# Performance work log

Hardware: AMD Instinct MI355X
Metric: run time of the kernel (lower is better)

Reference implementation:

```python
"""Hybrid Griffin-style decoder trunk: DEPTH layers, each = (adaLN-modulated pre-RMSNorm ->
parallel RG-LRU branch + stick-breaking attention branch, merged by per-channel sigmoid gates,
one output projection) followed by (adaLN-modulated pre-RMSNorm -> gated MLP with causal
depthwise conv between up-projection and activation).

Inputs:  x (BATCH, SEQ, D_MODEL) float32, c (BATCH, D_MODEL) float32, per-layer parameters
         stacked along a leading DEPTH axis.
Output:  (BATCH, SEQ, D_MODEL)
"""
import math
import jax, jax.numpy as jnp
from jax import lax
import numpy as np

D_MODEL = 1024
BATCH = 4
SEQ = 8192
DEPTH = 2

D_RNN = D_MODEL
RNN_HEADS = 8
RNN_BLOCK = D_RNN // RNN_HEADS
RNN_CONV = 4
RG_C = 8.0
ATT_HEADS = 8
HEAD_DIM = 128
ATT_WIDTH = ATT_HEADS * HEAD_DIM
Q_BLOCK = 128
D_FF = 3 * D_MODEL
FFN_CONV = 3
EPS = 1e-6
IN_SPLITS = (D_RNN, D_RNN, ATT_WIDTH, ATT_WIDTH, ATT_WIDTH, D_MODEL, D_MODEL)
D_IN = sum(IN_SPLITS)


def rmsnorm(x, g):
    x32 = x.astype(jnp.float32)
    y = x32 * lax.rsqrt(jnp.mean(x32 * x32, axis=-1, keepdims=True) + EPS)
    return (y * g.astype(jnp.float32)).astype(x.dtype)


def causal_dwconv(x, w, b):
    k_w = w.shape[0]
    s = x.shape[1]
    xp = jnp.pad(x, ((0, 0), (k_w - 1, 0), (0, 0)))
    out = b + w[0] * xp[:, 0:s]
    for k in range(1, k_w):
        out = out + w[k] * xp[:, k:k + s]
    return out


def rg_lru(x, wa, ba, wx, bx, lam):
    b_, s_, c_ = x.shape
    xh = x.reshape(b_, s_, RNN_HEADS, RNN_BLOCK)
    r = jax.nn.sigmoid(jnp.einsum('bshi,hij->bshj', xh, wa).reshape(b_, s_, c_) + ba)
    i = jax.nn.sigmoid(jnp.einsum('bshi,hij->bshj', xh, wx).reshape(b_, s_, c_) + bx)
    log_a = -RG_C * r.astype(jnp.float32) * jax.nn.softplus(-lam.astype(jnp.float32))
    a = jnp.exp(log_a)
    mult = jnp.sqrt(-jnp.expm1(2.0 * log_a))
    u = mult * (i * x).astype(jnp.float32)

    def step(h, inp):
        a_t, u_t = inp
        h = a_t * h + u_t
        return h, h

    h0 = jnp.zeros((b_, c_), jnp.float32)
    _, hs = lax.scan(step, h0, (jnp.swapaxes(a, 0, 1), jnp.swapaxes(u, 0, 1)))
    return jnp.swapaxes(hs, 0, 1).astype(x.dtype)


def head_rmsnorm(x, g):
    return rmsnorm(x, g)


def stick_breaking_attention(q, k, v):
    b_, s_, h_, d_ = q.shape
    nb = s_ // Q_BLOCK
    scale = 1.0 / math.sqrt(d_)
    kh = jnp.transpose(k, (0, 2, 1, 3))
    vh = jnp.transpose(v, (0, 2, 1, 3))
    qb = jnp.transpose(q.reshape(b_, nb, Q_BLOCK, h_, d_), (1, 0, 3, 2, 4))
    key_pos = jnp.arange(s_)

    def one_block(args):
        q_blk, blk = args
        q_pos = blk * Q_BLOCK + jnp.arange(Q_BLOCK)
        mask = key_pos[None, :] < q_pos[:, None]
        z = jnp.einsum('bhqd,bhkd->bhqk', q_blk, kh).astype(jnp.float32) * scale
        log_beta = jax.nn.log_sigmoid(z)
        log_1mb = jnp.where(mask, log_beta - z, 0.0)
        suffix = lax.cumsum(log_1mb, axis=3, reverse=True) - log_1mb
        attn = jnp.where(mask, jnp.exp(log_beta + suffix), 0.0)
        return jnp.einsum('bhqk,bhkd->bhqd', attn.astype(v.dtype), vh)

    out = lax.map(one_block, (qb, jnp.arange(nb)))
    return jnp.transpose(out, (1, 0, 3, 2, 4)).reshape(b_, s_, h_ * d_)


def setup_inputs(seed: int = 0) -> dict:
    key = jax.random.key(seed)
    ks = jax.random.split(key, 24)
    n = jax.random.normal
    L, D = DEPTH, D_MODEL
    u = jax.random.uniform(ks[10], (L, D_RNN), minval=0.9, maxval=0.999)
    a0 = u ** (1.0 / RG_C)
    lam = jnp.log(a0) - jnp.log1p(-a0)
    return {
        "x": n(ks[0], (BATCH, SEQ, D), jnp.float32),
        "c": n(ks[1], (BATCH, D), jnp.float32),
        "ada_w": n(ks[2], (L, D, 6 * D), jnp.float32) * (0.5 * D ** -0.5),
        "ada_b": n(ks[3], (L, 6 * D), jnp.float32) * 0.01,
        "norm1_g": 1.0 + 0.05 * n(ks[4], (L, D), jnp.float32),
        "w_in": n(ks[5], (L, D, D_IN), jnp.float32) * D ** -0.5,
        "conv_w": n(ks[6], (L, RNN_CONV, D_RNN), jnp.float32) * RNN_CONV ** -0.5,
        "conv_b": n(ks[7], (L, D_RNN), jnp.float32) * 0.01,
        "rg_wa": n(ks[8], (L, RNN_HEADS, RNN_BLOCK, RNN_BLOCK), jnp.float32) * RNN_BLOCK ** -0.5,
        "rg_ba": n(ks[9], (L, D_RNN), jnp.float32) * 0.01,
        "rg_wx": n(ks[11], (L, RNN_HEADS, RNN_BLOCK, RNN_BLOCK), jnp.float32) * RNN_BLOCK ** -0.5,
        "rg_bx": n(ks[12], (L, D_RNN), jnp.float32) * 0.01,
        "rg_lambda": lam.astype(jnp.float32),
        "q_norm_g": 1.0 + 0.05 * n(ks[13], (L, HEAD_DIM), jnp.float32),
        "k_norm_g": 1.0 + 0.05 * n(ks[14], (L, HEAD_DIM), jnp.float32),
        "w_out": n(ks[15], (L, D, D), jnp.float32) * D ** -0.5,
        "norm2_g": 1.0 + 0.05 * n(ks[16], (L, D), jnp.float32),
        "ffn_up": n(ks[17], (L, D, 2 * D_FF), jnp.float32) * D ** -0.5,
        "ffn_conv_w": n(ks[18], (L, FFN_CONV, 2 * D_FF), jnp.float32) * FFN_CONV ** -0.5,
        "ffn_conv_b": n(ks[19], (L, 2 * D_FF), jnp.float32) * 0.01,
        "ffn_down": n(ks[20], (L, D_FF, D), jnp.float32) * D_FF ** -0.5,
    }


def reference(x, c, ada_w, ada_b, norm1_g, w_in, conv_w, conv_b, rg_wa, rg_ba, rg_wx, rg_bx,
              rg_lambda, q_norm_g, k_norm_g, w_out, norm2_g, ffn_up, ffn_conv_w, ffn_conv_b,
              ffn_down):
    b_, s_, d_ = x.shape
    cuts = np.cumsum(IN_SPLITS)[:-1].tolist()
    for l in range(DEPTH):
        mod = c @ ada_w[l] + ada_b[l]
        sh1, sc1, gt1, sh2, sc2, gt2 = [m[:, None, :] for m in jnp.split(mod, 6, axis=-1)]

        h = rmsnorm(x, norm1_g[l]) * (1.0 + sc1) + sh1
        p = h @ w_in[l]
        xr, yr, q, k, v, ga, gb = jnp.split(p, cuts, axis=-1)

        xr = causal_dwconv(xr, conv_w[l], conv_b[l])
        y_a = rg_lru(xr, rg_wa[l], rg_ba[l], rg_wx[l], rg_bx[l], rg_lambda[l]) * jax.nn.gelu(yr)

        q = head_rmsnorm(q.reshape(b_, s_, ATT_HEADS, HEAD_DIM), q_norm_g[l])
        k = head_rmsnorm(k.reshape(b_, s_, ATT_HEADS, HEAD_DIM), k_norm_g[l])
        v = v.reshape(b_, s_, ATT_HEADS, HEAD_DIM)
        y_b = stick_breaking_attention(q, k, v)

        mix = jax.nn.sigmoid(ga) * y_a + jax.nn.sigmoid(gb) * y_b
        x = x + gt1 * (mix @ w_out[l])

        h2 = rmsnorm(x, norm2_g[l]) * (1.0 + sc2) + sh2
        up = causal_dwconv(h2 @ ffn_up[l], ffn_conv_w[l], ffn_conv_b[l])
        g_ff, v_ff = jnp.split(up, 2, axis=-1)
        x = x + gt2 * ((jax.nn.gelu(g_ff) * v_ff) @ ffn_down[l])
    return x
```

## Files before the change

kernel.hip:

```cpp
#include <hip/hip_runtime.h>
#include <hip/hip_cooperative_groups.h>
#include <cstdio>
#include <cstdint>
namespace cg = cooperative_groups;
__device__ __forceinline__ int opaque_tid(int wv) { int t; asm volatile("v_mbcnt_lo_u32_b32 %0, -1, 0\n\tv_mbcnt_hi_u32_b32 %0, -1, %0" : "=v"(t)); return t | (wv << 6); }
__device__ __forceinline__ int opaque_bid() { int t = blockIdx.x; asm volatile("" : "+s"(t)); return t; }
namespace pg8 {
#define PG8_LAS __attribute__((address_space(3)))
typedef unsigned short bf16_t;
typedef short bf16x8 __attribute__((ext_vector_type(8)));
typedef float f32x4 __attribute__((ext_vector_type(4)));
typedef unsigned u32x4 __attribute__((ext_vector_type(4)));
constexpr int BM = 256, BK = 64, HALF = 128, HTB = HALF * BK * 2  , STAGE_BYTES = 8 * HTB, NXCD = 8, WGM = 8;

__host__ __device__ __forceinline__ int lds_byte(int r, int c) { const int st = (r >> 4) * 2 + (c >> 5), rr = r & 15, cc = c & 31, ob = rr * 64 + cc * 2; return st * 1024 + (ob ^ (((ob >> 9) & 1) << 5)); }
__host__ __device__ __forceinline__ void stage_rc(int b, int& R, int& C) { const int st = b / 1024, sb = b % 1024, swz = sb ^ (((sb >> 9) & 1) << 5); R = (st >> 1) * 16 + swz / 64; C = (st & 1) * 32 + (swz % 64) / 2; }
__host__ __device__ __forceinline__ int perm32(int rho) { const int n = rho >> 4, i = rho & 15; return 8 * (i >> 2) + 4 * n + (i & 3); }

struct Unit { int pm, pn; };
struct Gemm { const bf16_t* A; const bf16_t* Bt; int M, N, K; };

struct StaticOrder {
    int nM, nN, nwg, G, c;
    __host__ __device__ void init(int M, int N, int G_, int c_) { nM = M / BM; nN = N / BM; nwg = nM * nN; G = G_; c = c_; }
// ... 252 lines not shown
}
__device__ __forceinline__ void xcd_barrier(const XcdBarrier& b, const int wv) {
    asm volatile("s_waitcnt vmcnt(0)" ::: "memory");
    __syncthreads();
    if (opaque_tid(wv) == 0) {
        unsigned* bar = b.bar;
        __builtin_amdgcn_s_waitcnt(0);
        unsigned nloc = b.st[0], nx = b.st[1];
        if (nloc == 0u) { xcd_barrier_complete(bar, b.x, nloc, nx); b.st[0] = nloc; b.st[1] = nx; }
        const unsigned old = xb_add(&bar[XB_XSUB(b.x)], 1u);
        const unsigned gen = old / nloc;
        if (old + 1u == (gen + 1u) * nloc) {
            __builtin_amdgcn_fence(__ATOMIC_RELEASE, "agent");
            asm volatile("s_waitcnt vmcnt(0)" ::: "memory");
            const unsigned og = xb_add(&bar[XB_TOP], 1u);
            const unsigned tg = og / nx;
            if (og + 1u == (tg + 1u) * nx) xb_add(&bar[XB_TOPGEN], 1u);
            else XB_SPIN(xb_ld(&bar[XB_TOPGEN]) == tg, bar);
            __builtin_amdgcn_fence(__ATOMIC_ACQUIRE, "agent");
            xb_add(&bar[XB_XGEN(b.x)], 1u);
            asm volatile("s_waitcnt vmcnt(0)" ::: "memory");
        } else {
            XB_SPIN(xb_ld(&bar[XB_XGEN(b.x)]) == gen, bar);
            __builtin_amdgcn_fence(__ATOMIC_ACQUIRE, "agent");
            asm volatile("s_waitcnt vmcnt(0)" ::: "memory");
        }
    }
    __syncthreads();
}

__device__ __forceinline__ float dpp_shr1(float x) { return __builtin_bit_cast(float, __builtin_amdgcn_update_dpp(0, __builtin_bit_cast(int, x), 0x111, 0xf, 0xf, false)); }
struct EpiConvAct {
    static constexpr bool PERM = true, AFTER_DRAIN = false;
    bf16_t* act; bf16_t* halo; const float* cw; const float* cb;
    __device__ __forceinline__ void operator()(const f32x4 (&acc)[2][2][4][2], const pg8::Unit& u, int wr, int wc, int fr, int fq) const {
        const int tb = u.pm * 256 + 128 * wr, c0 = u.pn * 128 + wc * 32 + 8 * fq;
        bf16_t* hp = halo + (size_t)(tb >> 7) * 4 * DFF2;
#pragma unroll
        for (int n = 0; n < 2; ++n) {
            const int c = c0 + 4 * n;
            const f32x4 bg = *(const f32x4*)(cb + c), bv = *(const f32x4*)(cb + DFF + c);
            const f32x4 wg0 = *(const f32x4*)(cw + c), wg1 = *(const f32x4*)(cw + DFF2 + c), wg2 = *(const f32x4*)(cw + 2 * DFF2 + c);
            const f32x4 wv0 = *(const f32x4*)(cw + DFF + c), wv1 = *(const f32x4*)(cw + DFF2 + DFF + c), wv2 = *(const f32x4*)(cw + 2 * DFF2 + DFF + c);
            f32x4 pg6, pg7, pv6, pv7;
#pragma unroll
            for (int j = 0; j < 4; ++j) { pg6[j] = dpp_shr1(acc[1][0][2][n][j]); pg7[j] = dpp_shr1(acc[1][0][3][n][j]); pv6[j] = dpp_shr1(acc[1][1][2][n][j]); pv7[j] = dpp_shr1(acc[1][1][3][n][j]); }
#pragma unroll
            for (int q = 0; q < 8; ++q) {
                const f32x4 g = acc[q >> 2][0][q & 3][n], v = acc[q >> 2][1][q & 3][n];
                const f32x4 g1 = q >= 1 ? acc[(q - 1 + 8) % 8 >> 2][0][(q - 1 + 8) % 8 & 3][n] : pg7, g2 = q >= 2 ? acc[(q - 2 + 8) % 8 >> 2][0][(q - 2 + 8) % 8 & 3][n] : (q == 1 ? pg7 : pg6);
                const f32x4 v1 = q >= 1 ? acc[(q - 1 + 8) % 8 >> 2][1][(q - 1 + 8) % 8 & 3][n] : pv7, v2 = q >= 2 ? acc[(q - 2 + 8) % 8 >> 2][1][(q - 2 + 8) % 8 & 3][n] : (q == 1 ? pv7 : pv6);
                const f32x4 g1e = q == 0 ? pg7 : g1, g2e = q == 0 ? pg6 : g2, v1e = q == 0 ? pv7 : v1, v2e = q == 0 ? pv6 : v2;
                float o[4];
#pragma unroll
                for (int j = 0; j < 4; ++j) { const float cg = bg[j] + wg0[j] * g2e[j] + wg1[j] * g1e[j] + wg2[j] * g[j]; const float cv = bv[j] + wv0[j] * v2e[j] + wv1[j] * v1e[j] + wv2[j] * v[j]; o[j] = gelu_tanh(cg) * cv; }
                if (fr > 0 || q >= 2) { u32x2 w; w.x = pk2(o[0], o[1]); w.y = pk2(o[2], o[3]); *(u32x2*)(act + (size_t)(tb + 8 * fr + q) * DFF + c) = w; }
                if ((fr == 0 && q < 2) || (fr == 15 && q >= 6)) { const int r = q < 2 ? q : q - 4; u32x2 wgp, wvp; wgp.x = pk2(g[0], g[1]); wgp.y = pk2(g[2], g[3]); wvp.x = pk2(v[0], v[1]); wvp.y = pk2(v[2], v[3]);
                    *(u32x2*)(hp + (size_t)r * DFF2 + c) = wgp; *(u32x2*)(hp + (size_t)r * DFF2 + DFF + c) = wvp; }
            }
        }
    }
};

struct Args { const float* in[21]; float* out; unsigned char* ws; };
typedef const __attribute__((address_space(4))) Args* ArgsP;

__device__ void p0_mod(ArgsP a, LAS unsigned char* lds, const int wv) {
    const int tid = opaque_tid(wv), w = tid >> 6, lane = tid & 63;
    const float* c = a->in[1]; const float* aw = a->in[2]; const float* ab = a->in[3]; float* mod = (float*)(a->ws + WS_MOD);
    LAS float* red = (LAS float*)lds;
    for (int grp = blockIdx.x; grp < NL * 6144 / 48; grp += gridDim.x) {
        const int gl = grp * 48 + (lane < 48 ? lane : 47), l = gl / 6144, j = gl % 6144;
        const float* wp = aw + (size_t)l * DM * 6144 + j;
        float s0 = 0.f, s1 = 0.f, s2 = 0.f, s3 = 0.f;
#pragma unroll 16
        for (int k = w * 128; k < w * 128 + 128; ++k) { const float wv = wp[(size_t)k * 6144]; s0 += c[k] * wv; s1 += c[DM + k] * wv; s2 += c[2 * DM + k] * wv; s3 += c[3 * DM + k] * wv; }
        red[(w * 4 + 0) * 64 + lane] = s0; red[(w * 4 + 1) * 64 + lane] = s1; red[(w * 4 + 2) * 64 + lane] = s2; red[(w * 4 + 3) * 64 + lane] = s3;
        __syncthreads();
        if (tid < 256 && lane < 48) { const int b = tid >> 6; float s = ab[(size_t)l * 6144 + j];
#pragma unroll
            for (int ww = 0; ww < 8; ++ww) s += red[(ww * 4 + b) * 64 + lane];
            mod[((size_t)l * NB + b) * 6144 + j] = s; }
        __syncthreads();
    }
    bf16_t* gw = (bf16_t*)(a->ws + WS_GW);
    for (size_t idx = (size_t)blockIdx.x * NTH + tid; idx < (size_t)NL * 2 * 8 * 128 * 128; idx += (size_t)gridDim.x * NTH) {
        const int i = idx & 127, j = (idx >> 7) & 127, h = (idx >> 14) & 7, mat = (idx >> 17) & 1, l = (int)(idx >> 18);
        const float* src = a->in[mat ? 10 : 8];
        const float v = src[(((size_t)l * 8 + h) * 128 + i) * 128 + j];
        gw[idx] = (bf16_t)(pk2(v, v) & 0xffff);
    }
}
struct TMat { const float* W; bf16_t* Wt; int K, N, rmode, ntn; };
__device__ __forceinline__ TMat tmat_of(ArgsP a, int mi) {
    const int l = mi >> 2, k = mi & 3; bf16_t* wl = (bf16_t*)(a->ws + WS_W) + (size_t)l * W_LAYER_E; TMat m;
    if (k == 0) { m.W = a->in[5] + (size_t)l * DM * DIN; m.Wt = wl; m.K = DM; m.N = DIN; m.rmode = 1; }
    else if (k == 1) { m.W = a->in[15] + (size_t)l * DM * DM; m.Wt = wl + W_IN_E; m.K = DM; m.N = DM; m.rmode = 0; }
    else if (k == 2) { m.W = a->in[17] + (size_t)l * DM * DFF2; m.Wt = wl + W_IN_E + W_OUT_E; m.K = DM; m.N = DFF2; m.rmode = 2; }
    else { m.W = a->in[20] + (size_t)l * DFF * DM; m.Wt = wl + W_IN_E + W_OUT_E + W_UP_E; m.K = DFF; m.N = DM; m.rmode = 0; }
    m.ntn = m.N / 64; return m;
}
constexpr int TILES_IN = (DM / 64) * (DIN / 64), TILES_OUT = (DM / 64) * (DM / 64), TILES_UP = (DM / 64) * (DFF2 / 64), TILES_DN = (DFF / 64) * (DM / 64), TILES_L = TILES_IN + TILES_OUT + TILES_UP + TILES_DN;
__device__ __forceinline__ void tile_of(int g, int& mi, int& tile) {
    const int l = g / TILES_L; int r = g - l * TILES_L; int k = 0;
    if (r >= TILES_IN) { r -= TILES_IN; k = 1; if (r >= TILES_OUT) { r -= TILES_OUT; k = 2; if (r >= TILES_UP) { r -= TILES_UP; k = 3; } } }
    mi = l * 4 + k; tile = r;
}
__device__ void p0_weights(ArgsP a, LAS unsigned char* lds, const int wv) {
    LAS float* t = (LAS float*)lds;
    const int tid = opaque_tid(wv); const int G = gridDim.x;
    int g = blockIdx.x; if (g >= NL * TILES_L) return;
    int mi, tile; tile_of(g, mi, tile); TMat m = tmat_of(a, mi);
    f32x4 v0, v1;
    { const int k0 = (tile / m.ntn) * 64, n0 = (tile % m.ntn) * 64; const float* p = m.W + (size_t)(k0 + (tid >> 4)) * m.N + n0 + (tid & 15) * 4; v0 = *(const f32x4*)p; v1 = *(const f32x4*)(p + (size_t)32 * m.N); }
    for (;;) {
        const int k0 = (tile / m.ntn) * 64, n0 = (tile % m.ntn) * 64; const TMat cm = m;
        { const int k = tid >> 4, n = (tid & 15) * 4;
          t[k * 65 + n] = v0[0]; t[k * 65 + n + 1] = v0[1]; t[k * 65 + n + 2] = v0[2]; t[k * 65 + n + 3] = v0[3];
          t[(k + 32) * 65 + n] = v1[0]; t[(k + 32) * 65 + n + 1] = v1[1]; t[(k + 32) * 65 + n + 2] = v1[2]; t[(k + 32) * 65 + n + 3] = v1[3]; }
        g += G; const bool more = g < NL * TILES_L;
        if (more) { tile_of(g, mi, tile); m = tmat_of(a, mi); const int k1 = (tile / m.ntn) * 64, n1 = (tile % m.ntn) * 64;
            const float* p = m.W + (size_t)(k1 + (tid >> 4)) * m.N + n1 + (tid & 15) * 4; v0 = *(const f32x4*)p; v1 = *(const f32x4*)(p + (size_t)32 * m.N); }
        __syncthreads();
        { const int n = tid >> 3, p = tid & 7; float v[8];
#pragma unroll
          for (int e = 0; e < 8; ++e) v[e] = t[(p * 8 + e) * 65 + n];
          u32x4 w; w.x = pk2(v[0], v[1]); w.y = pk2(v[2], v[3]); w.z = pk2(v[4], v[5]); w.w = pk2(v[6], v[7]);
          int nr = n0 + n; if (cm.rmode == 1) nr = nr < 2048 ? nr : (nr < 5120 ? nr + 2048 : nr - 3072);
          else if (cm.rmode == 2) nr = nr < DFF ? ((nr >> 7) * 256 + (nr & 127)) : (((nr - DFF) >> 7) * 256 + 128 + ((nr - DFF) & 127));
          *(u32x4*)(cm.Wt + (size_t)nr * cm.K + k0 + p * 8) = w; }
        __syncthreads();
        if (!more) break;
    }
}
__device__ void norm_phase(const float* __restrict__ x, const float* __restrict__ g, const float* __restrict__ modl  , int shk, int sck, bf16_t* __restrict__ xn, const int wv) {
    const int tid = opaque_tid(wv); const int w = tid >> 6, lane = tid & 63;
    for (int row = blockIdx.x * 8 + w; row < MTOK; row += gridDim.x * 8) {
        const int b = row / SEQ; const float* xr = x + (size_t)row * DM; f32x4 v[4]; float ss = 0.f;
#pragma unroll
        for (int i = 0; i < 4; ++i) { v[i] = *(const f32x4*)(xr + lane * 4 + 256 * i); ss += v[i][0] * v[i][0] + v[i][1] * v[i][1] + v[i][2] * v[i][2] + v[i][3] * v[i][3]; }
#pragma unroll
        for (int o = 32; o >= 1; o >>= 1) ss += __shfl_xor(ss, o);
        const float rstd = rsqrtf(ss * (1.0f / DM) + EPS);
        const float* sh = modl + (size_t)b * 6144 + shk * 1024; const float* sc = modl + (size_t)b * 6144 + sck * 1024;
#pragma unroll
        for (int i = 0; i < 4; ++i) { const int c = lane * 4 + 256 * i; const f32x4 gg = *(const f32x4*)(g + c), s1 = *(const f32x4*)(sc + c), s0 = *(const f32x4*)(sh + c);
            f32x4 y;
#pragma unroll
            for (int j = 0; j < 4; ++j) y[j] = v[i][j] * rstd * gg[j] * (1.0f + s1[j]) + s0[j];
            u32x2 o; o.x = pk2(y[0], y[1]); o.y = pk2(y[2], y[3]); *(u32x2*)(xn + (size_t)row * DM + c) = o; }
    }
}
constexpr int KP = 272, VP = 136;
constexpr float DEAD = -110.0f;
__device__ void attn_phase(ArgsP a, int l, LAS unsigned char* lds, const int wv) {
    const int tid = opaque_tid(wv), w = __builtin_amdgcn_readfirstlane(tid >> 6), lane = tid & 63, fr = lane & 15, fq = lane >> 4;
    LAS unsigned char* Ks = lds; LAS unsigned char* Vt = lds + 64 * KP; LAS int* flags = (LAS int*)(lds + 64 * KP + 128 * VP);
    const bf16_t* Qb = (const bf16_t*)(a->ws + WS_P); bf16_t* Yb = (bf16_t*)(a->ws + WS_P + 3 * PBUF); const bf16_t* Kb = (const bf16_t*)(a->ws + WS_P + PBUF); const bf16_t* Vb = (const bf16_t*)(a->ws + WS_P + 2 * PBUF);
    const float* gq = a->in[13] + l * 128; const float* gk = a->in[14] + l * 128;
    const int sp = tid & 15, skey = tid >> 4;
    float gks[8];
#pragma unroll
    for (int e = 0; e < 8; ++e) gks[e] = gk[sp * 8 + e];
    const int nunits = NB * 8 * (SEQ / 256);
    for (int unit = blockIdx.x; unit < nunits; unit += gridDim.x) {
        const int qt = (SEQ / 256 - 1) - unit / (NB * 8), bh = unit % (NB * 8), b = bh >> 3, hh = bh & 7;
        const size_t rowbase = (size_t)b * SEQ; const int t0 = qt * 256, r0 = t0 + 32 * w;
        bf16x8 qf[2][4];
#pragma unroll
        for (int rb = 0; rb < 2; ++rb) {
            const bf16_t* qp = Qb + (rowbase + r0 + 16 * rb + fr) * DM + hh * 128 + 8 * fq; u32x4 raw[4]; float ss = 0.f;
#pragma unroll
            for (int ks = 0; ks < 4; ++ks) { raw[ks] = *(const u32x4*)(qp + 32 * ks);
#pragma unroll
                for (int j = 0; j < 4; ++j) { const float x0 = bflo(raw[ks][j]), x1 = bfhi(raw[ks][j]); ss += x0 * x0 + x1 * x1; } }
            ss += __shfl_xor(ss, 16); ss += __shfl_xor(ss, 32);
            const float rs = rsqrtf(ss * (1.0f / 128.0f) + EPS) * 0.08838834764831845f;
#pragma unroll
            for (int ks = 0; ks < 4; ++ks) { u32x4 o;
#pragma unroll
                for (int j = 0; j < 4; ++j) { const int d = 32 * ks + 8 * fq + 2 * j; o[j] = pk2(bflo(raw[ks][j]) * rs * gq[d], bfhi(raw[ks][j]) * rs * gq[d + 1]); }
                qf[rb][ks] = __builtin_bit_cast(bf16x8, o); }
        }
        f32x4 O[2][8];
#pragma unroll
        for (int rb = 0; rb < 2; ++rb)
#pragma unroll
            for (int db = 0; db < 8; ++db) O[rb][db] = (f32x4){0.f, 0.f, 0.f, 0.f};
        float carry[2] = {0.f, 0.f};
        bool alive = true;
        for (int kb = qt * 4 + 3; kb >= 0; --kb) {
#pragma unroll
            for (int i = 0; i < 2; ++i) { const int key = skey + 32 * i; const size_t grow = rowbase + kb * 64 + key;
                const u32x4 kr = *(const u32x4*)(Kb + grow * DM + hh * 128 + sp * 8); const u32x4 vr = *(const u32x4*)(Vb + grow * DM + hh * 128 + sp * 8);
                float x[8]; float ss = 0.f;
#pragma unroll
                for (int j = 0; j < 4; ++j) { x[2 * j] = bflo(kr[j]); x[2 * j + 1] = bfhi(kr[j]); ss += x[2 * j] * x[2 * j] + x[2 * j + 1] * x[2 * j + 1]; }
                ss += __shfl_xor(ss, 1); ss += __shfl_xor(ss, 2); ss += __shfl_xor(ss, 4); ss += __shfl_xor(ss, 8);
                const float rs = rsqrtf(ss * (1.0f / 128.0f) + EPS);
                u32x4 o;
#pragma unroll
                for (int j = 0; j < 4; ++j) o[j] = pk2(x[2 * j] * rs * gks[2 * j], x[2 * j + 1] * rs * gks[2 * j + 1]);
                *(LAS u32x4*)(Ks + key * KP + sp * 16) = o;
#pragma unroll
                for (int j = 0; j < 4; ++j) { *(LAS bf16_t*)(Vt + (sp * 8 + 2 * j) * VP + key * 2) = (bf16_t)(vr[j] & 0xffff); *(LAS bf16_t*)(Vt + (sp * 8 + 2 * j + 1) * VP + key * 2) = (bf16_t)(vr[j] >> 16); }
            }
            __syncthreads();
            const bool active = alive && (kb * 64 < r0 + 31);
            if (active) {
                f32x4 S[2][4];
#pragma unroll
                for (int nb = 0; nb < 4; ++nb) {
                    bf16x8 kf[4];
#pragma unroll
                    for (int ks = 0; ks < 4; ++ks) kf[ks] = *(const LAS bf16x8*)(Ks + (16 * nb + fr) * KP + (32 * ks + 8 * fq) * 2);
#pragma unroll
                    for (int rb = 0; rb < 2; ++rb) { f32x4 s = (f32x4){0.f, 0.f, 0.f, 0.f};
#pragma unroll
                        for (int ks = 0; ks < 4; ++ks) s = __builtin_amdgcn_mfma_f32_16x16x32_bf16(kf[ks], qf[rb][ks], s, 0, 0, 0);
                        S[rb][nb] = s; }
                }
                unsigned pw[2][4][2];
#pragma unroll
                for (int rb = 0; rb < 2; ++rb) {
                    const int q = r0 + 16 * rb + fr; float lbv[4][4], suf[4][4], T[4], ab[4];
#pragma unroll
                    for (int nb = 0; nb < 4; ++nb) { float run = 0.f;
#pragma unroll
                        for (int e = 3; e >= 0; --e) { const int key = kb * 64 + 16 * nb + 4 * fq + e; const float z = S[rb][nb][e];
                            const float lb = fminf(z, 0.f) - __logf(1.0f + __expf(-fabsf(z))); const bool mk = key < q;
                            lbv[nb][e] = mk ? lb : -1e30f; suf[nb][e] = run; run += mk ? (lb - z) : 0.f; }
                        const float g1 = __shfl_xor(run, 16), g2 = __shfl_xor(run, 32), g3 = __shfl_xor(g1, 32);
                        T[nb] = run + g1 + g2 + g3; ab[nb] = fq == 0 ? (g1 + g2 + g3) : fq == 1 ? (g2 + g3) : fq == 2 ? g1 : 0.f; }
                    float hi = carry[rb];
#pragma unroll
                    for (int nb = 3; nb >= 0; --nb) { const float base = hi + ab[nb]; float p[4];
#pragma unroll
                        for (int e = 0; e < 4; ++e) p[e] = __expf(lbv[nb][e] + base + suf[nb][e]);
                        pw[rb][nb][0] = pk2(p[0], p[1]); pw[rb][nb][1] = pk2(p[2], p[3]); hi += T[nb]; }
                    carry[rb] = hi;
                }
#pragma unroll
                for (int ks2 = 0; ks2 < 2; ++ks2) {
                    bf16x8 pf[2];
#pragma unroll
                    for (int rb = 0; rb < 2; ++rb) { u32x4 t; t.x = pw[rb][2 * ks2][0]; t.y = pw[rb][2 * ks2][1]; t.z = pw[rb][2 * ks2 + 1][0]; t.w = pw[rb][2 * ks2 + 1][1]; pf[rb] = __builtin_bit_cast(bf16x8, t); }
#pragma unroll
                    for (int db = 0; db < 8; ++db) { const LAS unsigned char* vp = Vt + (16 * db + fr) * VP + (32 * ks2 + 4 * fq) * 2;
                        const u32x2 va = *(const LAS u32x2*)vp, vb = *(const LAS u32x2*)(vp + 32); u32x4 t; t.x = va.x; t.y = va.y; t.z = vb.x; t.w = vb.y; const bf16x8 vf = __builtin_bit_cast(bf16x8, t);
#pragma unroll
                        for (int rb = 0; rb < 2; ++rb) O[rb][db] = __builtin_amdgcn_mfma_f32_16x16x32_bf16(vf, pf[rb], O[rb][db], 0, 0, 0); }
                }
                alive = !__all((carry[0] < DEAD) && (carry[1] < DEAD));
            }
            if (lane == 0) flags[w] = alive ? 1 : 0;
            __syncthreads();
            int any = 0;
#pragma unroll
            for (int ww = 0; ww < 8; ++ww) any |= flags[ww];
            if (!any) break;
        }
#pragma unroll
        for (int rb = 0; rb < 2; ++rb) { bf16_t* op = Yb + (rowbase + r0 + 16 * rb + fr) * DM + hh * 128 + 4 * fq;
#pragma unroll
            for (int db = 0; db < 8; ++db) { u32x2 o; o.x = pk2(O[rb][db][0], O[rb][db][1]); o.y = pk2(O[rb][db][2], O[rb][db][3]); *(u32x2*)(op + 16 * db) = o; } }
        __syncthreads();
    }
}
constexpr int XP = 272;
template <bool FINAL>
__device__ void rnn_phase(ArgsP a, int l, LAS unsigned char* lds, const int wv) {
    const int tid = opaque_tid(wv), w = __builtin_amdgcn_readfirstlane(tid >> 6), lane = tid & 63, fr = lane & 15, fq = lane >> 4;
    LAS unsigned char* XC = lds; LAS unsigned char* HT = lds + RT * XP;
    const bf16_t* XR = (const bf16_t*)(a->ws + WS_P); const bf16_t* GY = (const bf16_t*)(a->ws + WS_P + PBUF); const bf16_t* SGA = (const bf16_t*)(a->ws + WS_P + 2 * PBUF);
    const bf16_t* SGB = (const bf16_t*)(a->ws + WS_P + 4 * PBUF); const bf16_t* YB = (const bf16_t*)(a->ws + WS_P + 3 * PBUF); bf16_t* MIX = (bf16_t*)(a->ws + WS_XN);
    float* SUM = (float*)(a->ws + WS_SUM); const float* HIN = (const float*)(a->ws + WS_HIN);
    const bf16_t* gw = (const bf16_t*)(a->ws + WS_GW) + (size_t)l * 2 * 8 * 16384;
    const float* cw = a->in[6] + (size_t)l * 4 * DM; const float* cb = a->in[7] + (size_t)l * DM;
    const float* ba = a->in[9] + (size_t)l * DM; const float* bx = a->in[11] + (size_t)l * DM; const float* lam = a->in[12] + (size_t)l * DM;
    const int sp = tid & 15, stok = tid >> 4;
    const int nunits = NB * 8 * NT;
    for (int unit = blockIdx.x; unit < nunits; unit += gridDim.x) {
        const int hh = unit & 7, b = (unit >> 3) & 3, j = unit >> 5; const int t0 = j * RT; const size_t rowbase = (size_t)b * SEQ;
        const int cbase = hh * 128;
        { float wv[4][8], bv[8];
#pragma unroll
          for (int e = 0; e < 8; ++e) { bv[e] = cb[cbase + sp * 8 + e];
#pragma unroll
              for (int k = 0; k < 4; ++k) wv[k][e] = cw[k * DM + cbase + sp * 8 + e]; }
#pragma unroll
          for (int i = 0; i < 4; ++i) { const int t = t0 + stok + 32 * i; float acc[8];
#pragma unroll
              for (int e = 0; e < 8; ++e) acc[e] = bv[e];
#pragma unroll
              for (int k = 0; k < 4; ++k) { const int ts = t - 3 + k; if (ts >= 0) { const u32x4 r = *(const u32x4*)(XR + (rowbase + ts) * DM + cbase + sp * 8);
#pragma unroll
                  for (int jj = 0; jj < 4; ++jj) { acc[2 * jj] += wv[k][2 * jj] * bflo(r[jj]); acc[2 * jj + 1] += wv[k][2 * jj + 1] * bfhi(r[jj]); } } }
              u32x4 o; o.x = pk2(acc[0], acc[1]); o.y = pk2(acc[2], acc[3]); o.z = pk2(acc[4], acc[5]); o.w = pk2(acc[6], acc[7]);
              *(LAS u32x4*)(XC + (stok + 32 * i) * XP + sp * 16) = o; } }
        bf16x8 wa[4], wx[4];
        { const bf16_t* pa = gw + ((size_t)(0 * 8 + hh) * 128 + 16 * w + fr) * 128 + 8 * fq; const bf16_t* px = gw + ((size_t)(1 * 8 + hh) * 128 + 16 * w + fr) * 128 + 8 * fq;
#pragma unroll
          for (int ks = 0; ks < 4; ++ks) { wa[ks] = *(const bf16x8*)(pa + 32 * ks); wx[ks] = *(const bf16x8*)(px + 32 * ks); } }
        const int c = cbase + 16 * w + fr;
        const float bac = ba[c], bxc = bx[c]; const float lm = lam[c]; const float sp8 = 8.0f * (fmaxf(-lm, 0.f) + __logf(1.0f + __expf(-fabsf(lm))));
        __syncthreads();
        f32x4 A[8], U[8];
#pragma unroll
        for (int mb = 0; mb < 8; ++mb) { f32x4 ra = (f32x4){0.f, 0.f, 0.f, 0.f}, rx = ra;
#pragma unroll
            for (int ks = 0; ks < 4; ++ks) { const bf16x8 xf = *(const LAS bf16x8*)(XC + (16 * mb + fr) * XP + (32 * ks + 8 * fq) * 2);
                ra = __builtin_amdgcn_mfma_f32_16x16x32_bf16(xf, wa[ks], ra, 0, 0, 0); rx = __builtin_amdgcn_mfma_f32_16x16x32_bf16(xf, wx[ks], rx, 0, 0, 0); }
#pragma unroll
            for (int e = 0; e < 4; ++e) { const float r = sigmoidf_(ra[e] + bac), ig = sigmoidf_(rx[e] + bxc); const float la = -sp8 * r; const float av = __expf(la);
                const float x2 = 2.0f * la; const float om = x2 > -0.02f ? -x2 * (1.0f + x2 * (0.5f + x2 * (1.0f / 6.0f))) : 1.0f - av * av;
                const float xc = bf2f(*(const LAS bf16_t*)(XC + (16 * mb + 4 * fq + e) * XP + (16 * w + fr) * 2));
                ra[e] = av; rx[e] = sqrtf(om) * ig * xc; }
            A[mb] = ra; U[mb] = rx; }
        float H = 0.f, Pp = 1.0f;
        if (FINAL) H = HIN[((size_t)b * NT + j) * DM + c];
#pragma unroll
        for (int mb = 0; mb < 8; ++mb) {
            float Ag = A[mb][0] * A[mb][1] * A[mb][2] * A[mb][3];
            float Ug = ((U[mb][0] * A[mb][1] + U[mb][1]) * A[mb][2] + U[mb][2]) * A[mb][3] + U[mb][3];
            { const float a1 = __shfl_up(Ag, 16), u1 = __shfl_up(Ug, 16); if (fq >= 1) { Ug = Ag * u1 + Ug; Ag = Ag * a1; } }
            { const float a2 = __shfl_up(Ag, 32), u2 = __shfl_up(Ug, 32); if (fq >= 2) { Ug = Ag * u2 + Ug; Ag = Ag * a2; } }
            if (FINAL) {
                const float ap = __shfl_up(Ag, 16), up = __shfl_up(Ug, 16);
                float h = fq == 0 ? H : ap * H + up;
#pragma unroll
                for (int e = 0; e < 4; ++e) { h = A[mb][e] * h + U[mb][e]; *(LAS bf16_t*)(HT + (16 * mb + 4 * fq + e) * XP + (16 * w + fr) * 2) = (bf16_t)(pk2(h, h) & 0xffff); }
            }
            const float Am = __shfl(Ag, 48 + fr), Um = __shfl(Ug, 48 + fr);
            H = Am * H + Um; Pp *= Am;
        }
        if (!FINAL) { if (fq == 0) { float* s = SUM + (((size_t)b * NT + j) * DM + c) * 2; s[0] = Pp; s[1] = H; } }
        else {
            __syncthreads();
#pragma unroll
            for (int i = 0; i < 4; ++i) { const int tl = stok + 32 * i; const size_t go = (rowbase + t0 + tl) * DM + cbase + sp * 8;
                const u32x4 hv = *(const LAS u32x4*)(HT + tl * XP + sp * 16); const u32x4 g = *(const u32x4*)(GY + go), s1 = *(const u32x4*)(SGA + go), s2 = *(const u32x4*)(SGB + go), yb = *(const u32x4*)(YB + go);
                u32x4 o;
#pragma unroll
                for (int jj = 0; jj < 4; ++jj) o[jj] = pk2(bflo(s1[jj]) * bflo(hv[jj]) * bflo(g[jj]) + bflo(s2[jj]) * bflo(yb[jj]), bfhi(s1[jj]) * bfhi(hv[jj]) * bfhi(g[jj]) + bfhi(s2[jj]) * bfhi(yb[jj]));
                *(u32x4*)(MIX + go) = o; }
        }
        __syncthreads();
    }
}
__device__ void carry_phase(ArgsP a, const int wv) {
    const float* SUM = (const float*)(a->ws + WS_SUM); float* HIN = (float*)(a->ws + WS_HIN);
    const int gt = blockIdx.x * NTH + opaque_tid(wv); if (gt >= NB * DM) return;
    const int b = gt / DM, c = gt % DM; float H = 0.f;
#pragma unroll 8
    for (int j = 0; j < NT; ++j) { const size_t o = ((size_t)b * NT + j) * DM + c; HIN[o] = H; const float p = SUM[o * 2], h = SUM[o * 2 + 1]; H = p * H + h; }
}
__device__ void ffn_fixup(ArgsP a, int l, const int wv) {
    bf16_t* ACT = (bf16_t*)(a->ws + WS_P); const bf16_t* HALO = (const bf16_t*)(a->ws + WS_P + ACT_BYTES);
    const float* cw = a->in[18] + (size_t)l * 3 * DFF2; const float* cb = a->in[19] + (size_t)l * DFF2;
    const int nitems = (MTOK / 128) * (DFF / 8);
    for (int it = blockIdx.x * NTH + opaque_tid(wv); it < nitems; it += gridDim.x * NTH) {
        const int cgp = it % (DFF / 8), wb = it / (DFF / 8); const int c0 = cgp * 8, t0 = wb * 128; const bool first = (t0 & (SEQ - 1)) == 0;
        const bf16_t* hc = HALO + (size_t)wb * 4 * DFF2; const bf16_t* hpv = hc - 4 * DFF2;
        u32x4 z = (u32x4){0, 0, 0, 0}; u32x4 gm2 = z, gm1 = z, vm2 = z, vm1 = z;
        if (!first) { gm2 = *(const u32x4*)(hpv + 2 * DFF2 + c0); gm1 = *(const u32x4*)(hpv + 3 * DFF2 + c0); vm2 = *(const u32x4*)(hpv + 2 * DFF2 + DFF + c0); vm1 = *(const u32x4*)(hpv + 3 * DFF2 + DFF + c0); }
        const u32x4 g0 = *(const u32x4*)(hc + c0), g1 = *(const u32x4*)(hc + DFF2 + c0), v0 = *(const u32x4*)(hc + DFF + c0), v1 = *(const u32x4*)(hc + DFF2 + DFF + c0);
        u32x4 o0, o1;
#pragma unroll
        for (int jj = 0; jj < 4; ++jj) {
            float r0[2], r1[2];
#pragma unroll
            for (int hl = 0; hl < 2; ++hl) { const int c = c0 + 2 * jj + hl;
                const float wg0 = cw[c], wg1 = cw[DFF2 + c], wg2 = cw[2 * DFF2 + c], wv0 = cw[DFF + c], wv1 = cw[DFF2 + DFF + c], wv2 = cw[2 * DFF2 + DFF + c], bg = cb[c], bv = cb[DFF + c];
                const float G2 = hl ? bfhi(gm2[jj]) : bflo(gm2[jj]), G1 = hl ? bfhi(gm1[jj]) : bflo(gm1[jj]), Ga = hl ? bfhi(g0[jj]) : bflo(g0[jj]), Gb = hl ? bfhi(g1[jj]) : bflo(g1[jj]);
                const float V2 = hl ? bfhi(vm2[jj]) : bflo(vm2[jj]), V1 = hl ? bfhi(vm1[jj]) : bflo(vm1[jj]), Va = hl ? bfhi(v0[jj]) : bflo(v0[jj]), Vb = hl ? bfhi(v1[jj]) : bflo(v1[jj]);
                r0[hl] = gelu_tanh(bg + wg0 * G2 + wg1 * G1 + wg2 * Ga) * (bv + wv0 * V2 + wv1 * V1 + wv2 * Va);
                r1[hl] = gelu_tanh(bg + wg0 * G1 + wg1 * Ga + wg2 * Gb) * (bv + wv0 * V1 + wv1 * Va + wv2 * Vb); }
            o0[jj] = pk2(r0[0], r0[1]); o1[jj] = pk2(r1[0], r1[1]); }
        *(u32x4*)(ACT + (size_t)t0 * DFF + c0) = o0; *(u32x4*)(ACT + (size_t)(t0 + 1) * DFF + c0) = o1;
    }
}
constexpr int LDS_BYTES = 136 * 1024;
__global__ void __launch_bounds__(NTH, 2) mk_fwd(Args a_unused) {
    ArgsP a = (ArgsP)__builtin_amdgcn_kernarg_segment_ptr(); asm volatile("" : "+s"(a));
    const int wv = __builtin_amdgcn_readfirstlane(threadIdx.x >> 6);
    extern __shared__ __attribute__((aligned(16))) unsigned char lds_raw[];
    LAS unsigned char* lds = (LAS unsigned char*)lds_raw;
    cg::grid_group grid = cg::this_grid();
    volatile LAS unsigned* xbst = (volatile LAS unsigned*)(lds + LDS_BYTES - 16);
    if (threadIdx.x < 4) xbst[threadIdx.x] = 0u;
    __syncthreads();
    const XcdBarrier xbar = xcd_barrier_post((unsigned*)(a->ws + WS_BAR), xbst);
    const int G = gridDim.x, bid = blockIdx.x;
    float* mod = (float*)(a->ws + WS_MOD);
    bf16_t* XN = (bf16_t*)(a->ws + WS_XN); bf16_t* P = (bf16_t*)(a->ws + WS_P);
#ifndef REPMASK
#define REPMASK 0
#endif
#ifndef XSYNC
#define XSYNC 0
#endif
#define RUN(k, ...) for (int _r = 0; _r < (((REPMASK >> (k)) & 1) ? 2 : 1); ++_r) { __VA_ARGS__ xcd_barrier(xbar, wv); }
    for (int _r = 0; _r < ((REPMASK & 1) ? 2 : 1); ++_r) { p0_mod(a, lds, wv); p0_weights(a, lds, wv); grid.sync(); }
    for (int _x = 0; _x < XSYNC; ++_x) xcd_barrier(xbar, wv);
    for (int l = 0; l < NL; ++l) {
        const float* modl = mod + (size_t)l * NB * 6144;
        const bf16_t* wl = (const bf16_t*)(a->ws + WS_W) + (size_t)l * W_LAYER_E;
        const float* xin = l == 0 ? a->in[0] : a->out;
        RUN(1, norm_phase(xin, a->in[4] + l * DM, modl, 0, 1, XN, wv);)
        RUN(2, { pg8::Gemm g{XN, wl + (size_t)4096 * DM, MTOK, 3072, DM}; pg8::StaticOrder S; S.init(MTOK, 3072, G, bid);
          EpiSplit E{P, (size_t)MTOK * DM, 0x0000, 0}; pg8::gemm_phase<EpiSplit, pg8::StaticOrder, true, true>(lds, g, S, E, wv); })
        RUN(3, attn_phase(a, l, lds, wv);)
        RUN(4, { pg8::Gemm g{XN, wl, MTOK, 4096, DM}; pg8::StaticOrder S; S.init(MTOK, 4096, G, bid);
          EpiSplit E{P, (size_t)MTOK * DM, 0x2210, 1}; pg8::gemm_phase<EpiSplit, pg8::StaticOrder, true, true>(lds, g, S, E, wv); })
        RUN(5, rnn_phase<false>(a, l, lds, wv);)
        RUN(6, carry_phase(a, wv);)
        RUN(7, rnn_phase<true>(a, l, lds, wv);)
        RUN(13, { pg8::Gemm g{XN, wl + W_IN_E, MTOK, DM, DM}; pg8::StaticOrder S; S.init(MTOK, DM, G, bid);
          EpiRes E{xin, a->out, modl + 2 * 1024, 0}; pg8::gemm_phase<EpiRes, pg8::StaticOrder, true, true>(lds, g, S, E, wv); })
// ... 32 lines not shown
```

Before: 3.940 ms.

## Rework stick-breaking attention: multiplicative probabilities, prefetched K/V, swizzled V transpose

The stick-breaking weights are now built in linear space as products of sigmoid and one-minus-sigmoid terms computed with exp2 and rcp, with log2(e) folded into the Q scale. This replaces the per-element log/exp log-space path and the final exp. K/V for the next key block are prefetched into registers before the current block's compute, and the V transpose is written as packed 32-bit pairs with an XOR swizzle to reduce LDS bank conflicts. The trailing barrier is dropped and masking only runs on diagonal blocks. The risk is underflow and precision loss from the linear-space products and from the clamp that replaces the log-domain threshold.

```diff
diff --git a/kernel.hip b/kernel.hip
--- a/kernel.hip
+++ b/kernel.hip
@@ -428,13 +428,13 @@
     }
 }
 constexpr int KP = 272, VP = 136;
-constexpr float DEAD = -110.0f;
+constexpr float DEAD = 1e-30f;
 __device__ void attn_phase(ArgsP a, int l, LAS unsigned char* lds, const int wv) {
     const int tid = opaque_tid(wv), w = __builtin_amdgcn_readfirstlane(tid >> 6), lane = tid & 63, fr = lane & 15, fq = lane >> 4;
     LAS unsigned char* Ks = lds; LAS unsigned char* Vt = lds + 64 * KP; LAS int* flags = (LAS int*)(lds + 64 * KP + 128 * VP);
     const bf16_t* Qb = (const bf16_t*)(a->ws + WS_P); bf16_t* Yb = (bf16_t*)(a->ws + WS_P + 3 * PBUF); const bf16_t* Kb = (const bf16_t*)(a->ws + WS_P + PBUF); const bf16_t* Vb = (const bf16_t*)(a->ws + WS_P + 2 * PBUF);
     const float* gq = a->in[13] + l * 128; const float* gk = a->in[14] + l * 128;
-    const int sp = tid & 15, skey = tid >> 4;
+    const int sp = tid & 15, skp = tid >> 4;
     float gks[8];
 #pragma unroll
     for (int e = 0; e < 8; ++e) gks[e] = gk[sp * 8 + e];
@@ -442,6 +442,10 @@
     for (int unit = blockIdx.x; unit < nunits; unit += gridDim.x) {
         const int qt = (SEQ / 256 - 1) - unit / (NB * 8), bh = unit % (NB * 8), b = bh >> 3, hh = bh & 7;
         const size_t rowbase = (size_t)b * SEQ; const int t0 = qt * 256, r0 = t0 + 32 * w;
+        int kb = qt * 4 + 3;
+        u32x4 kr[2], vr[2];
+#pragma unroll
+        for (int i = 0; i < 2; ++i) { const size_t grow = rowbase + kb * 64 + 2 * skp + i; kr[i] = *(const u32x4*)(Kb + grow * DM + hh * 128 + sp * 8); vr[i] = *(const u32x4*)(Vb + grow * DM + hh * 128 + sp * 8); }
         bf16x8 qf[2][4];
 #pragma unroll
         for (int rb = 0; rb < 2; ++rb) {
@@ -451,7 +455,7 @@
 #pragma unroll
                 for (int j = 0; j < 4; ++j) { const float x0 = bflo(raw[ks][j]), x1 = bfhi(raw[ks][j]); ss += x0 * x0 + x1 * x1; } }
             ss += __shfl_xor(ss, 16); ss += __shfl_xor(ss, 32);
-            const float rs = rsqrtf(ss * (1.0f / 128.0f) + EPS) * 0.08838834764831845f;
+            const float rs = rsqrtf(ss * (1.0f / 128.0f) + EPS) * (0.08838834764831845f * 1.4426950408889634f);
 #pragma unroll
             for (int ks = 0; ks < 4; ++ks) { u32x4 o;
 #pragma unroll
@@ -463,25 +467,26 @@
         for (int rb = 0; rb < 2; ++rb)
 #pragma unroll
             for (int db = 0; db < 8; ++db) O[rb][db] = (f32x4){0.f, 0.f, 0.f, 0.f};
-        float carry[2] = {0.f, 0.f};
+        float carry[2] = {1.f, 1.f};
         bool alive = true;
-        for (int kb = qt * 4 + 3; kb >= 0; --kb) {
-#pragma unroll
-            for (int i = 0; i < 2; ++i) { const int key = skey + 32 * i; const size_t grow = rowbase + kb * 64 + key;
-                const u32x4 kr = *(const u32x4*)(Kb + grow * DM + hh * 128 + sp * 8); const u32x4 vr = *(const u32x4*)(Vb + grow * DM + hh * 128 + sp * 8);
-                float x[8]; float ss = 0.f;
-#pragma unroll
-                for (int j = 0; j < 4; ++j) { x[2 * j] = bflo(kr[j]); x[2 * j + 1] = bfhi(kr[j]); ss += x[2 * j] * x[2 * j] + x[2 * j + 1] * x[2 * j + 1]; }
+        for (;;) {
+#pragma unroll
+            for (int i = 0; i < 2; ++i) { float x[8]; float ss = 0.f;
+#pragma unroll
+                for (int j = 0; j < 4; ++j) { x[2 * j] = bflo(kr[i][j]); x[2 * j + 1] = bfhi(kr[i][j]); ss += x[2 * j] * x[2 * j] + x[2 * j + 1] * x[2 * j + 1]; }
                 ss += __shfl_xor(ss, 1); ss += __shfl_xor(ss, 2); ss += __shfl_xor(ss, 4); ss += __shfl_xor(ss, 8);
                 const float rs = rsqrtf(ss * (1.0f / 128.0f) + EPS);
                 u32x4 o;
 #pragma unroll
                 for (int j = 0; j < 4; ++j) o[j] = pk2(x[2 * j] * rs * gks[2 * j], x[2 * j + 1] * rs * gks[2 * j + 1]);
-                *(LAS u32x4*)(Ks + key * KP + sp * 16) = o;
-#pragma unroll
-                for (int j = 0; j < 4; ++j) { *(LAS bf16_t*)(Vt + (sp * 8 + 2 * j) * VP + key * 2) = (bf16_t)(vr[j] & 0xffff); *(LAS bf16_t*)(Vt + (sp * 8 + 2 * j + 1) * VP + key * 2) = (bf16_t)(vr[j] >> 16); }
-            }
+                *(LAS u32x4*)(Ks + (2 * skp + i) * KP + sp * 16) = o; }
+            { const int wsz = skp ^ (sp & 14);
+#pragma unroll
+              for (int j = 0; j < 4; ++j) { *(LAS unsigned*)(Vt + (sp * 8 + 2 * j) * VP + wsz * 4) = (vr[0][j] & 0xffffu) | (vr[1][j] << 16); *(LAS unsigned*)(Vt + (sp * 8 + 2 * j + 1) * VP + wsz * 4) = (vr[0][j] >> 16) | (vr[1][j] & 0xffff0000u); } }
             __syncthreads();
+            if (kb > 0) {
+#pragma unroll
+                for (int i = 0; i < 2; ++i) { const size_t grow = rowbase + (kb - 1) * 64 + 2 * skp + i; kr[i] = *(const u32x4*)(Kb + grow * DM + hh * 128 + sp * 8); vr[i] = *(const u32x4*)(Vb + grow * DM + hh * 128 + sp * 8); } }
             const bool active = alive && (kb * 64 < r0 + 31);
             if (active) {
                 f32x4 S[2][4];
@@ -491,29 +496,29 @@
 #pragma unroll
                     for (int ks = 0; ks < 4; ++ks) kf[ks] = *(const LAS bf16x8*)(Ks + (16 * nb + fr) * KP + (32 * ks + 8 * fq) * 2);
 #pragma unroll
-                    for (int rb = 0; rb < 2; ++rb) { f32x4 s = (f32x4){0.f, 0.f, 0.f, 0.f};
-#pragma unroll
-                        for (int ks = 0; ks < 4; ++ks) s = __builtin_amdgcn_mfma_f32_16x16x32_bf16(kf[ks], qf[rb][ks], s, 0, 0, 0);
-                        S[rb][nb] = s; }
+                    for (int rb = 0; rb < 2; ++rb) { f32x4 sacc = (f32x4){0.f, 0.f, 0.f, 0.f};
+#pragma unroll
+                        for (int ks = 0; ks < 4; ++ks) sacc = __builtin_amdgcn_mfma_f32_16x16x32_bf16(kf[ks], qf[rb][ks], sacc, 0, 0, 0);
+                        S[rb][nb] = sacc; }
                 }
+                const bool diag = (kb * 64 + 63 >= r0);
                 unsigned pw[2][4][2];
 #pragma unroll
                 for (int rb = 0; rb < 2; ++rb) {
-                    const int q = r0 + 16 * rb + fr; float lbv[4][4], suf[4][4], T[4], ab[4];
-#pragma unroll
-                    for (int nb = 0; nb < 4; ++nb) { float run = 0.f;
-#pragma unroll
-                        for (int e = 3; e >= 0; --e) { const int key = kb * 64 + 16 * nb + 4 * fq + e; const float z = S[rb][nb][e];
-                            const float lb = fminf(z, 0.f) - __logf(1.0f + __expf(-fabsf(z))); const bool mk = key < q;
-                            lbv[nb][e] = mk ? lb : -1e30f; suf[nb][e] = run; run += mk ? (lb - z) : 0.f; }
+                    const int q = r0 + 16 * rb + fr; float bt[4][4], suf[4][4], T[4], ab[4];
+#pragma unroll
+                    for (int nb = 0; nb < 4; ++nb) { float run = 1.f;
+#pragma unroll
+                        for (int e = 3; e >= 0; --e) { const float z2 = __builtin_amdgcn_fmed3f(S[rb][nb][e], -115.f, 115.f);
+                            const float E = __builtin_amdgcn_exp2f(-z2); float be = __builtin_amdgcn_rcpf(1.0f + E); float om = E * be;
+                            if (diag) { const bool mk = (kb * 64 + 16 * nb + 4 * fq + e) < q; be = mk ? be : 0.f; om = mk ? om : 1.f; }
+                            bt[nb][e] = be; suf[nb][e] = run; run *= om; }
                         const float g1 = __shfl_xor(run, 16), g2 = __shfl_xor(run, 32), g3 = __shfl_xor(g1, 32);
-                        T[nb] = run + g1 + g2 + g3; ab[nb] = fq == 0 ? (g1 + g2 + g3) : fq == 1 ? (g2 + g3) : fq == 2 ? g1 : 0.f; }
+                        T[nb] = (run * g1) * (g2 * g3); ab[nb] = fq == 0 ? (g1 * g2 * g3) : fq == 1 ? (g2 * g3) : fq == 2 ? g1 : 1.f; }
                     float hi = carry[rb];
 #pragma unroll
-                    for (int nb = 3; nb >= 0; --nb) { const float base = hi + ab[nb]; float p[4];
-#pragma unroll
-                        for (int e = 0; e < 4; ++e) p[e] = __expf(lbv[nb][e] + base + suf[nb][e]);
-                        pw[rb][nb][0] = pk2(p[0], p[1]); pw[rb][nb][1] = pk2(p[2], p[3]); hi += T[nb]; }
+                    for (int nb = 3; nb >= 0; --nb) { const float base = hi * ab[nb];
+                        pw[rb][nb][0] = pk2(bt[nb][0] * base * suf[nb][0], bt[nb][1] * base * suf[nb][1]); pw[rb][nb][1] = pk2(bt[nb][2] * base * suf[nb][2], bt[nb][3] * base * suf[nb][3]); hi *= T[nb]; }
                     carry[rb] = hi;
                 }
 #pragma unroll
@@ -522,8 +527,9 @@
 #pragma unroll
                     for (int rb = 0; rb < 2; ++rb) { u32x4 t; t.x = pw[rb][2 * ks2][0]; t.y = pw[rb][2 * ks2][1]; t.z = pw[rb][2 * ks2 + 1][0]; t.w = pw[rb][2 * ks2 + 1][1]; pf[rb] = __builtin_bit_cast(bf16x8, t); }
 #pragma unroll
-                    for (int db = 0; db < 8; ++db) { const LAS unsigned char* vp = Vt + (16 * db + fr) * VP + (32 * ks2 + 4 * fq) * 2;
-                        const u32x2 va = *(const LAS u32x2*)vp, vb = *(const LAS u32x2*)(vp + 32); u32x4 t; t.x = va.x; t.y = va.y; t.z = vb.x; t.w = vb.y; const bf16x8 vf = __builtin_bit_cast(bf16x8, t);
+                    for (int db = 0; db < 8; ++db) { const LAS unsigned char* vrow = Vt + (16 * db + fr) * VP;
+                        const u32x2 va = *(const LAS u32x2*)(vrow + 4 * ((16 * ks2 + 2 * fq) ^ (2 * db))), vb = *(const LAS u32x2*)(vrow + 4 * ((16 * ks2 + 8 + 2 * fq) ^ (2 * db)));
+                        u32x4 t; t.x = va.x; t.y = va.y; t.z = vb.x; t.w = vb.y; const bf16x8 vf = __builtin_bit_cast(bf16x8, t);
 #pragma unroll
                         for (int rb = 0; rb < 2; ++rb) O[rb][db] = __builtin_amdgcn_mfma_f32_16x16x32_bf16(vf, pf[rb], O[rb][db], 0, 0, 0); }
                 }
@@ -534,13 +540,13 @@
             int any = 0;
 #pragma unroll
             for (int ww = 0; ww < 8; ++ww) any |= flags[ww];
-            if (!any) break;
+            --kb;
+            if (!any || kb < 0) break;
         }
 #pragma unroll
         for (int rb = 0; rb < 2; ++rb) { bf16_t* op = Yb + (rowbase + r0 + 16 * rb + fr) * DM + hh * 128 + 4 * fq;
 #pragma unroll
             for (int db = 0; db < 8; ++db) { u32x2 o; o.x = pk2(O[rb][db][0], O[rb][db][1]); o.y = pk2(O[rb][db][2], O[rb][db][3]); *(u32x2*)(op + 16 * db) = o; } }
-        __syncthreads();
     }
 }
 constexpr int XP = 272;
```

After: 3.627 ms. 8.0% less time.
